# Performance work log

Measured on AMD Instinct MI355X. Metric: run time of the kernel, lower is better.

The kernel has to match this reference:

```python
import math
import jax
import jax.numpy as jnp
from jax import lax
import numpy as np

D_MODEL = 2048
BATCH = 2
SEQ = 8192
DEPTH = 2

F32 = jnp.float32
HEAD_DIM = 64
GROUP_WIDTH = D_MODEL // 4
D_MIX = 4 * GROUP_WIDTH
CONV_WIDTH = 3
RWKV_HEADS = GROUP_WIDTH // HEAD_DIM
RWKV_DECAY_RANK = 96
RWKV_A_RANK = 96
RWKV_GATE_RANK = 128
RWKV_GN_EPS = 64e-5
ATT_HEADS = GROUP_WIDTH // HEAD_DIM
ATT_KV_HEADS = max(1, ATT_HEADS // 4)
WINDOW = 128
ATT_BLOCK = 128
N_BUCKETS = 32
NEG_INF = -1e30
S5_CH = 16
S5_GROUPS = GROUP_WIDTH // S5_CH
S5_STATE = 64
N_EXPERT_GROUPS = 4
EXPERTS_PER_GROUP = 8
N_EXPERTS = N_EXPERT_GROUPS * EXPERTS_PER_GROUP
TOP_K = 2
D_EXPERT = D_MODEL // 4
MOE_BLOCK = 128
ALPHA = (2 * DEPTH) ** 0.25
BETA = (8 * DEPTH) ** -0.25
LN_EPS = 1e-5
RW_OFF = 3 * GROUP_WIDTH
RW_COLS = 3 * GROUP_WIDTH + RWKV_DECAY_RANK + RWKV_A_RANK + RWKV_GATE_RANK
ATT_OFF = RW_OFF + RW_COLS
ATT_Q = ATT_HEADS * HEAD_DIM
ATT_KV = ATT_KV_HEADS * HEAD_DIM
S5_OFF = ATT_OFF + ATT_Q + 2 * ATT_KV
N_IN = S5_OFF + GROUP_WIDTH


def layer_norm(x, gain=None, bias=None, eps=LN_EPS):
    x32 = x.astype(F32)
    mean = jnp.mean(x32, axis=-1, keepdims=True)
    var = jnp.mean(jnp.square(x32 - mean), axis=-1, keepdims=True)
    y = (x32 - mean) * lax.rsqrt(var + eps)
    if gain is not None:
        y = y * gain.astype(F32) + bias.astype(F32)
    return y


def ada_input(x, shift, scale):
    return (layer_norm(x) * (1.0 + scale[:, None, :]) + shift[:, None, :]).astype(x.dtype)


def short_conv_mixer(b_gate, c_gate, h, conv_w):
    z = c_gate * h
    z = lax.conv_general_dilated(z, conv_w[:, None, :].astype(z.dtype), window_strides=(1,),
                                 padding=[(CONV_WIDTH - 1, 0)],
                                 dimension_numbers=('NWC', 'WIO', 'NWC'),
                                 feature_group_count=z.shape[-1])
    return b_gate * z


def wkv7_scan(r, decay, k, v, a_vec, b_vec):
    Bsz, _, H, N = r.shape

    def step(state, inp):
        r_t, w_t, k_t, v_t, a_t, b_t = inp
        sa = jnp.einsum('bhvk,bhk->bhv', state, a_t)
        state = (state * w_t[:, :, None, :] + v_t[..., :, None] * k_t[..., None, :]
                 + sa[..., :, None] * b_t[..., None, :])
        return state, jnp.einsum('bhvk,bhk->bhv', state, r_t)

    xs = tuple(jnp.swapaxes(t, 0, 1) for t in (r, decay, k, v, a_vec, b_vec))
    _, ys = lax.scan(step, jnp.zeros((Bsz, H, N, N), F32), xs)
    return jnp.swapaxes(ys, 0, 1)


def rwkv7_mixer(cols, mu, w0, w2, a0, a2, g2, k_k, k_a, r_k, gn_g, gn_b):
    Bsz, S, _ = cols.shape
    G = GROUP_WIDTH
    p = cols.astype(F32)
    p_prev = jnp.pad(p, ((0, 0), (1, 0), (0, 0)))[:, :-1]
    p = p + (p_prev - p) * mu.astype(F32)
    r, k, v = p[..., :G], p[..., G:2 * G], p[..., 2 * G:3 * G]
    o = 3 * G
    w_lo = p[..., o:o + RWKV_DECAY_RANK]
    o += RWKV_DECAY_RANK
    a_lo = p[..., o:o + RWKV_A_RANK]
    o += RWKV_A_RANK
    g_lo = p[..., o:o + RWKV_GATE_RANK]
    w = -jax.nn.softplus(-(w0 + jnp.tanh(w_lo) @ w2)) - 0.5
    decay = jnp.exp(-jnp.exp(w))
    a = jax.nn.sigmoid(a0 + a_lo @ a2)
    g = jax.nn.sigmoid(g_lo) @ g2

    def heads(t):
        return t.reshape(Bsz, S, RWKV_HEADS, HEAD_DIM)

    kk = heads(k * k_k)
    kk = kk / jnp.maximum(jnp.sqrt(jnp.sum(kk * kk, axis=-1, keepdims=True)), 1e-12)
    k = k * (1.0 + (a - 1.0) * k_a)
    rh, kh, vh = heads(r), heads(k), heads(v)
    y = wkv7_scan(rh, heads(decay), kh, vh, -kk, kk * heads(a))
    mean = jnp.mean(y, axis=-1, keepdims=True)
    var = jnp.mean(jnp.square(y - mean), axis=-1, keepdims=True)
    y = ((y - mean) * lax.rsqrt(var + RWKV_GN_EPS)).reshape(Bsz, S, G) * gn_g + gn_b
    bonus = jnp.sum(rh * kh * r_k, axis=-1, keepdims=True) * vh
    return (y + bonus.reshape(Bsz, S, G)) * g


def t5_bucket(rel):
    n = jnp.maximum(rel, 0)
    max_exact = N_BUCKETS // 2
    n_f = jnp.maximum(n, 1).astype(F32)
    large = max_exact + (jnp.log(n_f / max_exact) / math.log(WINDOW / max_exact)
                         * (N_BUCKETS - max_exact)).astype(jnp.int32)
    return jnp.where(n < max_exact, n, jnp.minimum(large, N_BUCKETS - 1))


def swa_sink_attention(q, k, v, sinks, rel_bias):
    Bsz, S, _ = q.shape
    nb = S // ATT_BLOCK
    rep = ATT_HEADS // ATT_KV_HEADS
    qb = q.astype(F32).reshape(Bsz, nb, ATT_BLOCK, ATT_KV_HEADS, rep, HEAD_DIM)

    def with_prev(t):
        t = t.astype(F32).reshape(Bsz, nb, ATT_BLOCK, ATT_KV_HEADS, HEAD_DIM)
        prev = jnp.concatenate([jnp.zeros_like(t[:, :1]), t[:, :-1]], axis=1)
        return jnp.concatenate([prev, t], axis=2)

    kw, vw = with_prev(k), with_prev(v)
    scores = jnp.einsum('bnqgrd,bnkgd->bngrqk', qb, kw) * (HEAD_DIM ** -0.5)
    qi = jnp.arange(ATT_BLOCK)[:, None]
    kj = jnp.arange(2 * ATT_BLOCK)[None, :]
    rel = qi + ATT_BLOCK - kj
    bias = rel_bias.astype(F32)[t5_bucket(rel)]
    bias = jnp.transpose(bias, (2, 0, 1)).reshape(ATT_KV_HEADS, rep, ATT_BLOCK, 2 * ATT_BLOCK)
    key_pos = jnp.arange(nb)[:, None] * ATT_BLOCK + kj - ATT_BLOCK
    valid = ((rel >= 0) & (rel < WINDOW))[None] & (key_pos >= 0)[:, None, :]
    scores = jnp.where(valid[None, :, None, None], scores + bias, NEG_INF)
    sink = jnp.broadcast_to(sinks.astype(F32).reshape(1, 1, ATT_KV_HEADS, rep, 1, 1),
                            scores.shape[:-1] + (1,))
    probs = jax.nn.softmax(jnp.concatenate([scores, sink], axis=-1), axis=-1)[..., :-1]
    out = jnp.einsum('bngrqk,bnkgd->bnqgrd', probs, vw)
    return out.reshape(Bsz, S, ATT_Q)


def s5_mixer(u, lam_re, lam_im, log_dt, b_re, b_im, c_re, c_im, d_skip, glu_w, glu_b):
    Bsz, S, _ = u.shape
    u32 = u.astype(F32).reshape(Bsz, S, S5_GROUPS, S5_CH)
    lr, li = lam_re.astype(F32), lam_im.astype(F32)
    delta = jnp.exp(log_dt.astype(F32))[:, None]
    mag = jnp.exp(lr * delta)
    ab_re, ab_im = mag * jnp.cos(li * delta), mag * jnp.sin(li * delta)
    den = lr * lr + li * li
    z_re = ((ab_re - 1.0) * lr + ab_im * li) / den
    z_im = (ab_im * lr - (ab_re - 1.0) * li) / den
    br, bi = b_re.astype(F32), b_im.astype(F32)
    bb_re = z_re[..., None] * br - z_im[..., None] * bi
    bb_im = z_re[..., None] * bi + z_im[..., None] * br
    bu_re = jnp.einsum('gpc,bsgc->bsgp', bb_re, u32)
    bu_im = jnp.einsum('gpc,bsgc->bsgp', bb_im, u32)
    a_re = jnp.broadcast_to(ab_re, (1, S) + ab_re.shape)
    a_im = jnp.broadcast_to(ab_im, (1, S) + ab_im.shape)

    def combine(e1, e2):
        a1r, a1i, b1r, b1i = e1
        a2r, a2i, b2r, b2i = e2
        return (a2r * a1r - a2i * a1i, a2r * a1i + a2i * a1r,
                a2r * b1r - a2i * b1i + b2r, a2r * b1i + a2i * b1r + b2i)

    _, _, xr, xi = lax.associative_scan(combine, (a_re, a_im, bu_re, bu_im), axis=1)
    y = (jnp.einsum('gcp,bsgp->bsgc', c_re.astype(F32), xr)
         - jnp.einsum('gcp,bsgp->bsgc', c_im.astype(F32), xi)
         + d_skip.astype(F32) * u32)
    y = jax.nn.gelu(y.reshape(Bsz, S, GROUP_WIDTH))
    return y * jax.nn.sigmoid(y @ glu_w.astype(F32) + glu_b.astype(F32))


def hierarchical_moe(h, wg, bg, we, be, w1, w3, w2):
    Bsz, S, D = h.shape
    T = Bsz * S
    ht = h.reshape(T, D)
    h32 = ht.astype(F32)
    g_probs = jax.nn.softmax(h32 @ wg.astype(F32) + bg.astype(F32), axis=-1)
    g_val, g_idx = lax.top_k(g_probs, 1)
    e_logits = (h32 @ we.astype(F32) + be.astype(F32)).reshape(T, N_EXPERT_GROUPS, EXPERTS_PER_GROUP)
    e_logits = jnp.take_along_axis(e_logits, g_idx[:, :, None], axis=1)[:, 0]
    e_val, e_idx = lax.top_k(e_logits, TOP_K)
    weights = jax.nn.softmax(e_val, axis=-1) * g_val
    expert_id = g_idx * EXPERTS_PER_GROUP + e_idx
    n_assign = T * TOP_K
    n_rows = ((n_assign + N_EXPERTS * (MOE_BLOCK - 1) + MOE_BLOCK - 1) // MOE_BLOCK) * MOE_BLOCK
    n_blocks = n_rows // MOE_BLOCK
    flat_e = expert_id.reshape(n_assign)
    flat_tok = jnp.repeat(jnp.arange(T, dtype=jnp.int32), TOP_K)
    order = jnp.argsort(flat_e)
    se, stok, sw = flat_e[order], flat_tok[order], weights.reshape(n_assign)[order]
    counts = jnp.bincount(flat_e, length=N_EXPERTS)
    padded = ((counts + MOE_BLOCK - 1) // MOE_BLOCK) * MOE_BLOCK
    pad_end = jnp.cumsum(padded)
    pad_start = pad_end - padded
    raw_start = jnp.cumsum(counts) - counts
    dest = pad_start[se] + (jnp.arange(n_assign) - raw_start[se])
    row_tok = jnp.zeros((n_rows,), jnp.int32).at[dest].set(stok)
    block_expert = jnp.minimum(
        jnp.searchsorted(pad_end, jnp.arange(n_blocks) * MOE_BLOCK, side='right'), N_EXPERTS - 1)
    xb = ht[row_tok].reshape(n_blocks, MOE_BLOCK, D)

    def expert_block(args):
        xblk, e = args
        return (jax.nn.silu(xblk @ w1[e]) * (xblk @ w3[e])) @ w2[e]

    yr = lax.map(expert_block, (xb, block_expert)).reshape(n_rows, D)
    ya = yr[dest].astype(F32) * sw[:, None]
    return jax.ops.segment_sum(ya, stok, num_segments=T).reshape(Bsz, S, D)


def setup_inputs(seed: int = 0) -> dict:
    key = jax.random.key(seed)
    keys = jax.random.split(key, 48)
    counter = [0]

    def nxt():
        k = keys[counter[0]]
        counter[0] += 1
        return k

    def nrm(shape, scale):
        return jax.random.normal(nxt(), shape, F32) * scale

    def unif(shape, lo, hi):
        return jax.random.uniform(nxt(), shape, F32, lo, hi)

    L, D, G = DEPTH, D_MODEL, GROUP_WIDTH
    col_scale = np.ones((N_IN,), np.float32)
# ... rest of the reference not shown
```

## Files before the change

kernel.hip:

```cpp
#include <hip/hip_runtime.h>
#include <cstdio>
#include <cstdint>
namespace pg8 {
#define PG8_LAS __attribute__((address_space(3)))
typedef unsigned short bf16_t;
typedef short bf16x8 __attribute__((ext_vector_type(8)));
typedef float f32x4 __attribute__((ext_vector_type(4)));
typedef unsigned u32x4 __attribute__((ext_vector_type(4)));
constexpr int BM = 256, BK = 64, HALF = 128, HTB = HALF * BK * 2  , STAGE_BYTES = 8 * HTB, NXCD = 8, WGM = 8;

__host__ __device__ __forceinline__ int lds_byte(int r, int c) { const int st = (r >> 4) * 2 + (c >> 5), rr = r & 15, cc = c & 31, ob = rr * 64 + cc * 2; return st * 1024 + (ob ^ (((ob >> 9) & 1) << 5)); }
__host__ __device__ __forceinline__ void stage_rc(int b, int& R, int& C) { const int st = b / 1024, sb = b % 1024, swz = sb ^ (((sb >> 9) & 1) << 5); R = (st >> 1) * 16 + swz / 64; C = (st & 1) * 32 + (swz % 64) / 2; }
__host__ __device__ __forceinline__ int perm32(int rho) { const int n = rho >> 4, i = rho & 15; return 8 * (i >> 2) + 4 * n + (i & 3); }


struct Unit { int pm, pn, po; };
struct Gemm { const bf16_t* A; const bf16_t* Bt; int K; };

struct StaticOrder {
    int nM, nN, nwg, G, c;
    __device__ void init(int M, int N, int G_, int c_) { nM = M / BM; nN = N / BM; nwg = nM * nN; G = G_; c = c_; }
    __device__ bool next(int i, Unit& u) const {
        const long L = (long)i * G + c; if (L >= nwg) return false;
        int wgid = (int)L; { const int q = nwg / NXCD, r = nwg % NXCD, xcd = wgid % NXCD, off = wgid / NXCD; wgid = (xcd < r ? xcd * (q + 1) : r * (q + 1) + (xcd - r) * q) + off; }
// ... 320 lines not shown
constexpr int TSCR = 64 * 65 * 4;
DI void transpose_item(const float* W, int K, int N, bf16* WT, int k0, int n0, int drow0, LAS float* scr, int lane) {
    f32x4 r[16]; const int rs = lane >> 4, cj = 4 * (lane & 15);
#pragma unroll
    for (int i = 0; i < 16; ++i) r[i] = *(const GAS f32x4*)(W + (size_t)(k0 + 4 * i + rs) * N + n0 + cj);
#pragma unroll
    for (int i = 0; i < 16; ++i) { LAS float* d = scr + (4 * i + rs) * 65 + cj; d[0] = r[i].x; d[1] = r[i].y; d[2] = r[i].z; d[3] = r[i].w; }
    LDS_WAIT(); asm volatile("" ::: "memory");
    const int c = lane & 7;
#pragma unroll
    for (int j = 0; j < 8; ++j) { const int n = (lane >> 3) + 8 * j; const LAS float* q = scr + (8 * c) * 65 + n;
        v4u o; o.x = cvt_pk_bf16(q[0 * 65], q[1 * 65]); o.y = cvt_pk_bf16(q[2 * 65], q[3 * 65]); o.z = cvt_pk_bf16(q[4 * 65], q[5 * 65]); o.w = cvt_pk_bf16(q[6 * 65], q[7 * 65]);
        *(GAS v4u*)(WT + (size_t)(drow0 + n) * K + k0 + 8 * c) = o; }
    LDS_WAIT(); asm volatile("" ::: "memory");
}
DI void phase_wprep_a(KArgs A, const Frame& F, int l, int wid, int nw) {
    LAS float* scr = (LAS float*)(F.lds + RING_OFF + F.wave * TSCR);
    const int gw = wid, NGW = nw;
    { const float* W = A->in[I_WIN] + (size_t)l * D * NIN; bf16* WT = (bf16*)(A->ws + ws_win(l));
      constexpr int NB = NIN / 64, ITEMS = (D / 64) * NB;
      for (int it = gw; it < ITEMS; it += NGW) { const int kb = it / NB, nb = it % NB; transpose_item(W, D, NIN, WT, 64 * kb, 64 * nb, 64 * nb, scr, F.lane); }
      for (int i = gw * 64 + F.lane; i < (NINP - NIN) * D / 8; i += NGW * 64) *(GAS v4u*)(WT + (size_t)NIN * D + (size_t)i * 8) = (v4u){0u, 0u, 0u, 0u};
    }
    const int gt = wid * 64 + F.lane, NGT = nw * 64;
    { bf16* L0 = (bf16*)(A->ws + ws_lora(l)); bf16* L1 = L0 + 512 * 96; bf16* L2 = L1 + 512 * 96;
      const float* w2 = A->in[I_W2] + (size_t)l * 96 * 512; const float* a2 = A->in[I_A2] + (size_t)l * 96 * 512; const float* g2 = A->in[I_G2] + (size_t)l * 128 * 512;
      for (int i = gt; i < 512 * 96; i += NGT) { const int n = i / 96, k = i % 96; L0[i] = (bf16)(cvt_pk_bf16(w2[k * 512 + n], 0.f) & 0xffffu); L1[i] = (bf16)(cvt_pk_bf16(a2[k * 512 + n], 0.f) & 0xffffu); }
      for (int i = gt; i < 512 * 128; i += NGT) { const int n = i / 128, k = i % 128; L2[i] = (bf16)(cvt_pk_bf16(g2[k * 512 + n], 0.f) & 0xffffu); }
    }
    { unsigned char* sc = A->ws + ws_s5c(l);
      for (int i = gt; i < 32 * 64; i += NGT) { const int g = i >> 6;
          const float lr = A->in[I_LRE][l * 2048 + i], li = A->in[I_LIM][l * 2048 + i], dt = expf(A->in[I_LOGDT][l * 32 + g]);
          const float mag = expf(lr * dt), ar = mag * cosf(li * dt), ai = mag * sinf(li * dt);
          float pr = ar, pi = ai;
#pragma unroll
          for (int s = 0; s < 6; ++s) { const float nr = pr * pr - pi * pi, ni = 2.f * pr * pi; pr = nr; pi = ni; }
          ((f32x4*)(sc + S5C_LAM))[i] = (f32x4){ar, ai, pr, pi};
          const float den = lr * lr + li * li, zr = ((ar - 1.f) * lr + ai * li) / den, zi = (ai * lr - (ar - 1.f) * li) / den;
// ... 7 lines not shown
          cp[i] = (bf16)(cvt_pk_bf16(v, 0.f) & 0xffffu); }
    }
    {
        constexpr int NCG = 12288 / 256, ITEMS = NCG * KS_MOD, ROWS = D / KS_MOD;
        for (int it = gw; it < ITEMS; it += NGW) {
            const int ll = l, r = it, cg = r / KS_MOD, ks = r % KS_MOD, col = cg * 256 + 4 * F.lane;
            const float* wp = A->in[I_WADA] + ((size_t)ll * D + ks * ROWS) * 12288 + col; const float* cv = A->in[I_C] + ks * ROWS;
            f32x4 a0 = {0.f, 0.f, 0.f, 0.f}, a1 = {0.f, 0.f, 0.f, 0.f};
#pragma unroll 8
            for (int k = 0; k < ROWS; ++k) { const f32x4 w = *(const GAS f32x4*)(wp + (size_t)k * 12288); const float s0 = siluf_(cv[k]), s1 = siluf_(cv[D + k]); a0 += w * s0; a1 += w * s1; }
            float* mp = (float*)(A->ws + WS_MODP) + ((size_t)(ll * KS_MOD + ks) * 2) * 12288 + col;
            *(GAS f32x4*)mp = a0; *(GAS f32x4*)(mp + 12288) = a1;
        }
    }
}
DI void phase_wprep_b(KArgs A, const Frame& F, int l, int wv0, int nwv) {
    LAS float* scr = (LAS float*)(F.lds + RING_OFF + F.wave * TSCR);
    const int gw = F.blk * NWAVES + F.wave - wv0, NGW = nwv;
    if (gw < 0) return;
    constexpr int IT_O = (D / 64) * (D / 64), IT_G = (512 / 64) * (512 / 64), IT_13 = (D / 64) * (DEXP / 64), IT_2 = (DEXP / 64) * (D / 64);
    constexpr int TOTAL = IT_O + IT_G + NEXP * (2 * IT_13 + IT_2);
    for (int it = gw; it < TOTAL; it += NGW) {
        int r = it;
        if (r < IT_O) { const int nbk = D / 64, kb = r / nbk, nb = r % nbk; transpose_item(A->in[I_WOUT] + (size_t)l * D * D, D, D, (bf16*)(A->ws + WS_WOUT), 64 * kb, 64 * nb, 64 * nb, scr, F.lane); continue; } r -= IT_O;
        if (r < IT_G) { const int nbk = 512 / 64, kb = r / nbk, nb = r % nbk; transpose_item(A->in[I_GLUW] + (size_t)l * 512 * 512, 512, 512, (bf16*)(A->ws + WS_GLU), 64 * kb, 64 * nb, 64 * nb, scr, F.lane); continue; } r -= IT_G;
        const int e = r / (2 * IT_13 + IT_2); r %= (2 * IT_13 + IT_2);
        if (r < 2 * IT_13) { const int which = r / IT_13, rr = r % IT_13, nbk = DEXP / 64, kb = rr / nbk, nb = rr % nbk, n0 = 64 * nb;
            const float* W = A->in[which ? I_MW3 : I_MW1] + ((size_t)l * NEXP + e) * D * DEXP;
            const int drow0 = e * 1024 + (n0 >> 7) * 256 + which * 128 + (n0 & 127);
            transpose_item(W, D, DEXP, (bf16*)(A->ws + WS_W13), 64 * kb, n0, drow0, scr, F.lane); continue; }
        r -= 2 * IT_13;
        { const int nbk = D / 64, kb = r / nbk, nb = r % nbk; const float* W = A->in[I_MW2] + ((size_t)l * NEXP + e) * DEXP * D;
          transpose_item(W, DEXP, D, (bf16*)(A->ws + WS_W2), 64 * kb, 64 * nb, e * 2048 + 64 * nb, scr, F.lane); }
    }
// ... 116 lines not shown
    static constexpr bool PERM = true, AFTER_DRAIN = false;
    bf16* O; const float* roww;
    DI void operator()(const f32x4 (&acc)[2][2][4][2], const pg8::Unit& u, int wr, int wc, int fr, int fq) const {
        const int row0 = u.pm * 256 + wr * 64 + fr, col0 = u.po * 256 + wc * 32 + 8 * fq;
#pragma unroll
        for (int ai = 0; ai < 2; ++ai)
#pragma unroll
            for (int m = 0; m < 4; ++m) { const int row = row0 + ai * 128 + m * 16; const float s = roww[row]; bf16* rowp = O + (size_t)row * D + col0;
#pragma unroll
                for (int bj = 0; bj < 2; ++bj) { const f32x4 v0 = acc[ai][bj][m][0] * s, v1 = acc[ai][bj][m][1] * s;
                    v4u w; w.x = cvt_pk_bf16(v0[0], v0[1]); w.y = cvt_pk_bf16(v0[2], v0[3]); w.z = cvt_pk_bf16(v1[0], v1[1]); w.w = cvt_pk_bf16(v1[2], v1[3]);
                    *(GAS v4u*)(rowp + bj * 128) = w; } }
    }
};

DI void conv_part(KArgs A, const Frame& F, int l, int blk0, int nblk) {
    const bf16* P = (const bf16*)(A->ws + WS_P); bf16* Y = (bf16*)(A->ws + WS_YCAT); const float* cw = A->in[I_CONVW] + (size_t)l * 3 * GW;
    for (int i = (F.blk - blk0) * NT + F.tid; i < T * 64; i += nblk * NT) { const int t = i >> 6, c = (i & 63) * 8, ts = t & (SEQ - 1);
        const bf16* pr = P + (size_t)t * NINP + c;
        const v4u bg = *(const GAS v4u*)pr, c0 = *(const GAS v4u*)(pr + 512), h0 = *(const GAS v4u*)(pr + 1024);
        v4u c1 = {0u, 0u, 0u, 0u}, h1 = c1, c2 = c1, h2 = c1;
        if (ts >= 1) { c1 = *(const GAS v4u*)(pr - NINP + 512); h1 = *(const GAS v4u*)(pr - NINP + 1024); }
        if (ts >= 2) { c2 = *(const GAS v4u*)(pr - 2 * NINP + 512); h2 = *(const GAS v4u*)(pr - 2 * NINP + 1024); }
        const unsigned bgv[4] = {bg.x, bg.y, bg.z, bg.w}, c0v[4] = {c0.x, c0.y, c0.z, c0.w}, h0v[4] = {h0.x, h0.y, h0.z, h0.w}, c1v[4] = {c1.x, c1.y, c1.z, c1.w},
                       h1v[4] = {h1.x, h1.y, h1.z, h1.w}, c2v[4] = {c2.x, c2.y, c2.z, c2.w}, h2v[4] = {h2.x, h2.y, h2.z, h2.w};
        unsigned o[4];
#pragma unroll
        for (int k = 0; k < 4; ++k) {
            const float w0a = cw[c + 2 * k], w1a = cw[GW + c + 2 * k], w2a = cw[2 * GW + c + 2 * k], w0b = cw[c + 2 * k + 1], w1b = cw[GW + c + 2 * k + 1], w2b = cw[2 * GW + c + 2 * k + 1];
            const float ya = bf_lo(bgv[k]) * (w0a * bf_lo(c2v[k]) * bf_lo(h2v[k]) + w1a * bf_lo(c1v[k]) * bf_lo(h1v[k]) + w2a * bf_lo(c0v[k]) * bf_lo(h0v[k]));
            const float yb = bf_hi(bgv[k]) * (w0b * bf_hi(c2v[k]) * bf_hi(h2v[k]) + w1b * bf_hi(c1v[k]) * bf_hi(h1v[k]) + w2b * bf_hi(c0v[k]) * bf_hi(h0v[k]));
            o[k] = cvt_pk_bf16(ya, yb); }
        *(GAS v4u*)(Y + (size_t)t * D + c) = (v4u){o[0], o[1], o[2], o[3]}; }
// ... 67 lines not shown
    const v4u a = *(const GAS v4u*)cur; v4u b = {0u, 0u, 0u, 0u}; if (has_prev) b = *(const GAS v4u*)prv;
    const f32x4 m0 = *(const GAS f32x4*)mu, m1 = *(const GAS f32x4*)(mu + 4);
    const float av[8] = {bf_lo(a.x), bf_hi(a.x), bf_lo(a.y), bf_hi(a.y), bf_lo(a.z), bf_hi(a.z), bf_lo(a.w), bf_hi(a.w)};
    const float bv[8] = {bf_lo(b.x), bf_hi(b.x), bf_lo(b.y), bf_hi(b.y), bf_lo(b.z), bf_hi(b.z), bf_lo(b.w), bf_hi(b.w)};
    const float mv[8] = {m0.x, m0.y, m0.z, m0.w, m1.x, m1.y, m1.z, m1.w};
#pragma unroll
    for (int i = 0; i < 8; ++i) o[i] = av[i] + (bv[i] - av[i]) * mv[i];
}
DI void lerp4(const bf16* cur, const bf16* prv, bool has_prev, const float* mu, float (&o)[4]) {
    const v2u a = *(const GAS v2u*)cur; v2u b = {0u, 0u}; if (has_prev) b = *(const GAS v2u*)prv;
    const f32x4 m0 = *(const GAS f32x4*)mu;
    o[0] = bf_lo(a.x) + (bf_lo(b.x) - bf_lo(a.x)) * m0.x; o[1] = bf_hi(a.x) + (bf_hi(b.x) - bf_hi(a.x)) * m0.y;
    o[2] = bf_lo(a.y) + (bf_lo(b.y) - bf_lo(a.y)) * m0.z; o[3] = bf_hi(a.y) + (bf_hi(b.y) - bf_hi(a.y)) * m0.w;
}
constexpr size_t RWB = (size_t)T * GW;
DI void rwkv_prep_part(KArgs A, const Frame& F, int l, int blk0, int nblk) {
    const bf16* P = (const bf16*)(A->ws + WS_P); float* RW = (float*)(A->ws + WS_RW); f32x4* SC = (f32x4*)(A->ws + WS_RWSC);
    const bf16* L0 = (const bf16*)(A->ws + ws_lora(l)); const bf16* L1 = L0 + 512 * 96; const bf16* L2 = L1 + 512 * 96;
    const float* mu = A->in[I_MU] + (size_t)l * RW_COLS;
    const int lane = F.lane, fr = lane & 15, fq = lane >> 4;
    const int gw = (F.blk - blk0) * NWAVES + F.wave, NGW = nblk * NWAVES;
    for (int item = gw; item < (T / 16) * 8; item += NGW) {
        const int tg = item >> 3, h = item & 7, t = tg * 16 + fr; const bool hp = (t & (SEQ - 1)) != 0;
        const bf16* pc = P + (size_t)t * NINP + RW_OFF; const bf16* pp = pc - NINP;
        bf16x8 fw[3], fa[3], fg[4];
#pragma unroll
        for (int s = 0; s < 3; ++s) { float v[8]; const int c = 1536 + 32 * s + 8 * fq; lerp8(pc + c, pp + c, hp, mu + c, v);
            v4u o; o.x = cvt_pk_bf16(tanhf_(v[0]), tanhf_(v[1])); o.y = cvt_pk_bf16(tanhf_(v[2]), tanhf_(v[3])); o.z = cvt_pk_bf16(tanhf_(v[4]), tanhf_(v[5])); o.w = cvt_pk_bf16(tanhf_(v[6]), tanhf_(v[7])); fw[s] = as_frag(o); }
#pragma unroll
        for (int s = 0; s < 3; ++s) { float v[8]; const int c = 1632 + 32 * s + 8 * fq; lerp8(pc + c, pp + c, hp, mu + c, v);
            v4u o; o.x = cvt_pk_bf16(v[0], v[1]); o.y = cvt_pk_bf16(v[2], v[3]); o.z = cvt_pk_bf16(v[4], v[5]); o.w = cvt_pk_bf16(v[6], v[7]); fa[s] = as_frag(o); }
#pragma unroll
        for (int s = 0; s < 4; ++s) { float v[8]; const int c = 1728 + 32 * s + 8 * fq; lerp8(pc + c, pp + c, hp, mu + c, v);
            v4u o; o.x = cvt_pk_bf16(sigmoidf_(v[0]), sigmoidf_(v[1])); o.y = cvt_pk_bf16(sigmoidf_(v[2]), sigmoidf_(v[3])); o.z = cvt_pk_bf16(sigmoidf_(v[4]), sigmoidf_(v[5])); o.w = cvt_pk_bf16(sigmoidf_(v[6]), sigmoidf_(v[7])); fg[s] = as_frag(o); }
        float ss = 0.f;
#pragma unroll
        for (int nt = 0; nt < 4; ++nt) { const int c = 64 * h + 16 * nt + 4 * fq; float k4[4]; lerp4(pc + 512 + c, pp + 512 + c, hp, mu + 512 + c, k4);
            const f32x4 kkw = *(const GAS f32x4*)(A->in[I_KK] + l * GW + c);
#pragma unroll
            for (int i = 0; i < 4; ++i) { const float kq = k4[i] * kkw[i]; ss += kq * kq; } }
        ss += __shfl_xor(ss, 16); ss += __shfl_xor(ss, 32);
        const float inv = rcpf_(fmaxf(sqrtf(ss), 1e-12f));
        float br = 0.f, kr = 0.f, rkr = 0.f;
#pragma unroll 1
        for (int nt = 0; nt < 4; ++nt) { const int cb = 64 * h + 16 * nt, nrow = cb + fr;
            f32x4 aw = {0.f, 0.f, 0.f, 0.f}, ac = aw, ag = aw;
#pragma unroll
            for (int s = 0; s < 3; ++s) { aw = MFMA16(as_frag(*(const GAS v4u*)(L0 + nrow * 96 + 32 * s + 8 * fq)), fw[s], aw); ac = MFMA16(as_frag(*(const GAS v4u*)(L1 + nrow * 96 + 32 * s + 8 * fq)), fa[s], ac); }
#pragma unroll
            for (int s = 0; s < 4; ++s) ag = MFMA16(as_frag(*(const GAS v4u*)(L2 + nrow * 128 + 32 * s + 8 * fq)), fg[s], ag);
            const int c = cb + 4 * fq;
            float r4[4], k4[4], v4[4]; lerp4(pc + c, pp + c, hp, mu + c, r4); lerp4(pc + 512 + c, pp + 512 + c, hp, mu + 512 + c, k4); lerp4(pc + 1024 + c, pp + 1024 + c, hp, mu + 1024 + c, v4);
            const f32x4 w0 = *(const GAS f32x4*)(A->in[I_W0] + l * GW + c), a0 = *(const GAS f32x4*)(A->in[I_A0] + l * GW + c), kkw = *(const GAS f32x4*)(A->in[I_KK] + l * GW + c), kaw = *(const GAS f32x4*)(A->in[I_KA] + l * GW + c),
                        rkw = *(const GAS f32x4*)(A->in[I_RK] + l * GW + c);
            f32x4 o_wr, o_kp, o_de, o_v, o_g, o_al, o_be;
#pragma unroll
            for (int i = 0; i < 4; ++i) {
                const float x = -(w0[i] + aw[i]);
                const float sp = (x > 20.f) ? x : __logf(1.f + __expf(x));
                const float wv = -sp - 0.5f, de = __expf(-__expf(wv));
                const float a = sigmoidf_(a0[i] + ac[i]);
                const float kn = k4[i] * kkw[i] * inv, be = kn * a;
                const float kpv = k4[i] * (1.f + (a - 1.f) * kaw[i]);
                o_al[i] = -kn; o_be[i] = be; o_de[i] = de; o_wr[i] = de * r4[i]; o_kp[i] = kpv; o_v[i] = v4[i]; o_g[i] = ag[i];
                br += be * r4[i]; kr += kpv * r4[i]; rkr += r4[i] * kpv * rkw[i]; }
            const size_t o = (size_t)t * GW + c;
            *(GAS f32x4*)(RW + 1 * RWB + o) = o_de;
#define RW_ST16(k_, v_) *(GAS v2u*)((bf16*)(RW + (k_) * RWB) + o) = (v2u){cvt_pk_safe((v_)[0], (v_)[1]), cvt_pk_safe((v_)[2], (v_)[3])}
            RW_ST16(0, o_al); RW_ST16(2, o_wr); RW_ST16(3, o_kp); RW_ST16(4, o_be); RW_ST16(5, o_v); RW_ST16(6, o_g); }
#undef RW_ST16
        br += __shfl_xor(br, 16); br += __shfl_xor(br, 32); kr += __shfl_xor(kr, 16); kr += __shfl_xor(kr, 32); rkr += __shfl_xor(rkr, 16); rkr += __shfl_xor(rkr, 32);
        if (fq == 0) SC[(size_t)t * 8 + h] = (f32x4){br, kr, rkr, 0.f};
    }
}

template <bool FINAL>
DI void s5_pass(KArgs A, const Frame& F, int l, int blk0, int nblk) {
    const bf16* P = (const bf16*)(A->ws + WS_P); const unsigned char* sc = A->ws + ws_s5c(l);
    f32x2* E = (f32x2*)(A->ws + WS_S5E); const f32x2* X0 = (const f32x2*)(A->ws + WS_S5X); bf16* YS = (bf16*)(A->ws + WS_YS);
    const int lane = F.lane, fr = lane & 15, fq = lane >> 4;
    const int gw = (F.blk - blk0) * NWAVES + F.wave, NGW = nblk * NWAVES;
    constexpr int XP = 272;
    LAS unsigned char* xs = F.lds + RING_OFF + F.wave * (32 * XP);
    for (int item = gw; item < BATCH * 32 * 128; item += NGW) {
        const int b = item >> 12, g = (item >> 7) & 31, ch = item & 127, t0 = b * SEQ + 64 * ch;
        const f32x4 lam = ((const f32x4*)(sc + S5C_LAM))[g * 64 + lane];
        float bre[16], bim[16];
        { const f32x4* bp = (const f32x4*)((const float*)(sc + S5C_BB) + (size_t)(g * 64 + lane) * 32);
#pragma unroll
          for (int q = 0; q < 4; ++q) { const f32x4 a = bp[q], c = bp[4 + q]; bre[4 * q] = a.x; bre[4 * q + 1] = a.y; bre[4 * q + 2] = a.z; bre[4 * q + 3] = a.w; bim[4 * q] = c.x; bim[4 * q + 1] = c.y; bim[4 * q + 2] = c.z; bim[4 * q + 3] = c.w; } }
        const bf16* up = P + (size_t)(t0 + lane) * NINP + S5_OFF + 16 * g;
        const v4u u0 = *(const GAS v4u*)up, u1 = *(const GAS v4u*)(up + 8);
        const unsigned uw[8] = {u0.x, u0.y, u0.z, u0.w, u1.x, u1.y, u1.z, u1.w};
        float xr = 0.f, xi = 0.f;
        if (FINAL) { const f32x2 x0 = X0[(size_t)item * 64 + lane]; xr = x0.x; xi = x0.y; }
        bf16x8 cf[4];
// ... 488 lines not shown
#define REP_ST1 1
#define NREP(k) (1 + ((REPMASK >> (k)) & 1))
#define SEAM(k) do { if (IN(k) && IN((k) + 1)) { for (int br_ = 0; br_ < BARREP; ++br_) xcd_barrier(bar); } } while (0)
template <int l> DI void run_layer(KArgs A0, LAS unsigned char* lds, const XcdBarrier& bar, const int lo, const int hi) {
    KArgs A = A0; Frame F;
    {
        constexpr int p0 = l * NPH;

        for (int rep_ = 0; rep_ < NREP(0); ++rep_) { A = launder(A0); F = mkframe(lds); if (IN(p0 + 0) && l == 0) phase_wprep_a(A, F, l, F.blk * NWAVES + F.wave, F.G * NWAVES);
        if (NREP(0) > 1) __syncthreads(); } SEAM(p0 + 0);
        for (int rep_ = 0; rep_ < NREP(1); ++rep_) { A = launder(A0); F = mkframe(lds); if (IN(p0 + 1) && l == 0) phase_ln_in(A, F, l);
        if (NREP(1) > 1) __syncthreads(); } SEAM(p0 + 1);
        for (int rep_ = 0; rep_ < NREP(2); ++rep_) { A = launder(A0); F = mkframe(lds); if (IN(p0 + 2)) { pg8::Gemm g{(const bf16*)(A->ws + WS_H), (const bf16*)(A->ws + ws_win(l)), D}; pg8::StaticOrder S; S.init(T, NINP, F.G, F.blk);
            EpiP E{(bf16*)(A->ws + WS_P), NINP}; pg8::gemm_phase<EpiP, pg8::StaticOrder, true, true>(F.lds + RING_OFF, g, S, E); }
        if (NREP(2) > 1) __syncthreads(); } SEAM(p0 + 2);
        for (int rep_ = 0; rep_ < NREP(3); ++rep_) { A = launder(A0); F = mkframe(lds); if (IN(p0 + 3)) { for (int q_ = 0; q_ < REP_PREP; ++q_) rwkv_prep_part(A, F, l, 0, F.G); for (int q_ = 0; q_ < REP_S5A; ++q_) s5_pass<false>(A, F, l, 0, F.G); }
        if (NREP(3) > 1) __syncthreads(); } SEAM(p0 + 3);
        for (int rep_ = 0; rep_ < NREP(4); ++rep_) { A = launder(A0); F = mkframe(lds); if (IN(p0 + 4)) {
            if (F.blk < 8) s5_carry(A, F, l, 0);
            for (int q_ = 0; q_ < REP_ATT; ++q_) attn_part(A, F, l, 0, F.G, 0, 256);
            __syncthreads();
            { const int item = F.blk * NWAVES + F.wave; for (int q_ = 0; q_ < REP_ST1; ++q_) if (CKEN & 1) if (item < 2048) rwkv_chunk_stage1(A, F, item, (LAS float*)(F.lds + RING_OFF + F.wave * 16384)); } }
        if (NREP(4) > 1) __syncthreads(); } SEAM(p0 + 4);
        for (int rep_ = 0; rep_ < NREP(5); ++rep_) { A = launder(A0); F = mkframe(lds); if (IN(p0 + 5)) {
            if (F.blk < S2WG) { for (int r2_ = 0; r2_ < REP_S2; ++r2_) if (F.wave < 4) rwkv_chunk_stage2(A, F, F.blk, F.wave); }
            else if (CHUNK_Y_TO_Z && F.blk < 72) rwkv_scan(A, F, F.blk - 8);
            else { constexpr int B0 = CHUNK_Y_TO_Z ? 72 : S2WG; for (int q_ = 0; q_ < REP_S5C; ++q_) s5_pass<true>(A, F, l, B0, F.G - B0); for (int q_ = 0; q_ < REP_CONV; ++q_) conv_part(A, F, l, B0, F.G - B0); __syncthreads();
                for (int r4_ = 0; r4_ < REP4B; ++r4_) phase_wprep_b(A, F, l, B0 * NWAVES, (F.G - B0) * NWAVES);
                if (l + 1 < DEPTH) phase_wprep_a(A, F, l + 1, (F.blk - B0) * NWAVES + F.wave, (F.G - B0) * NWAVES); } }
        if (NREP(5) > 1) __syncthreads(); } SEAM(p0 + 5);
        for (int rep_ = 0; rep_ < NREP(6); ++rep_) { A = launder(A0); F = mkframe(lds); if (IN(p0 + 6)) {
            if (F.blk < 128) { pg8::Gemm g{(const bf16*)(A->ws + WS_YS), (const bf16*)(A->ws + WS_GLU), 512}; pg8::StaticOrder S; S.init(T, 512, 128, F.blk);
                EpiGlu E{(const bf16*)(A->ws + WS_YS), (bf16*)(A->ws + WS_YCAT), A->in[I_GLUB] + l * GW}; pg8::gemm_phase<EpiGlu, pg8::StaticOrder, true, true>(F.lds + RING_OFF, g, S, E); }
            else { for (int item = (F.blk - 128) * NWAVES + F.wave; item < 2048; item += (F.G - 128) * NWAVES) if (CKEN & 4) rwkv_chunk_stage3(A, F, item); } }
        if (NREP(6) > 1) __syncthreads(); } SEAM(p0 + 6);
        for (int rep_ = 0; rep_ < NREP(7); ++rep_) { A = launder(A0); F = mkframe(lds); if (IN(p0 + 7)) rwkv_post_part(A, F, l, 0, F.G);
        if (NREP(7) > 1) __syncthreads(); } SEAM(p0 + 7);
        for (int rep_ = 0; rep_ < NREP(8); ++rep_) { A = launder(A0); F = mkframe(lds); if (IN(p0 + 8)) { LAS float* g1p = (LAS float*)(F.lds + XTRA_OFF); stage_mod(A, g1p, l, 2, 1.f, F.tid); __syncthreads();
            pg8::Gemm g{(const bf16*)(A->ws + WS_YCAT), (const bf16*)(A->ws + WS_WOUT), D}; pg8::StaticOrder S; S.init(T, D, F.G, F.blk);
            const float* xin = (l == 0) ? A->in[I_X] : (const float*)A->out; EpiZ E{xin, (float*)(A->ws + WS_Z), g1p}; pg8::gemm_phase<EpiZ, pg8::StaticOrder, true, true>(F.lds + RING_OFF, g, S, E); }
        if (NREP(8) > 1) __syncthreads(); } SEAM(p0 + 8);
        for (int rep_ = 0; rep_ < NREP(9); ++rep_) { A = launder(A0); F = mkframe(lds); if (IN(p0 + 9)) phase_ln2(A, F, l);
        if (NREP(9) > 1) __syncthreads(); } SEAM(p0 + 9);
        for (int rep_ = 0; rep_ < NREP(10); ++rep_) { A = launder(A0); F = mkframe(lds); if (IN(p0 + 10)) phase_router(A, F, l);
        if (NREP(10) > 1) __syncthreads(); } SEAM(p0 + 10);
        for (int rep_ = 0; rep_ < NREP(11); ++rep_) { A = launder(A0); F = mkframe(lds); if (IN(p0 + 11)) phase_dispatch(A, F);
        if (NREP(11) > 1) __syncthreads(); } SEAM(p0 + 11);
        for (int rep_ = 0; rep_ < NREP(12); ++rep_) { A = launder(A0); F = mkframe(lds); if (IN(p0 + 12)) { const int* te = (const int*)(A->ws + WS_MISC + MI_TILEE); pg8::Gemm g{(const bf16*)(A->ws + WS_XB), (const bf16*)(A->ws + WS_W13), D};
            pg8::GroupedOrder S{te[MAXTILES], 4, F.G, F.blk, te}; EpiMoeA E{(bf16*)(A->ws + WS_HMID)}; pg8::gemm_phase<EpiMoeA, pg8::GroupedOrder, true, true>(F.lds + RING_OFF, g, S, E); }
        if (NREP(12) > 1) __syncthreads(); } SEAM(p0 + 12);
        for (int rep_ = 0; rep_ < NREP(13); ++rep_) { A = launder(A0); F = mkframe(lds); if (IN(p0 + 13)) { const int* te = (const int*)(A->ws + WS_MISC + MI_TILEE); pg8::Gemm g{(const bf16*)(A->ws + WS_HMID), (const bf16*)(A->ws + WS_W2), DEXP};
// ... 55 lines not shown
```

Before: 3.722 ms.

## Stage RWKV LoRA weights in LDS, split waves across phases, reschedule GLU/stage3

The RWKV prep pass now assigns one head per block and stages that head's LoRA weights, mixing coefficients and per-channel parameters in LDS, replacing repeated global loads. Inputs are loaded up front and all lerps are done in one unified loop. In phase 5, waves 0-3 of each block run the S5 pass, the conv and the small weight prep, while waves 4-7 run the big weight transposes concurrently; the block-wide syncthreads there is removed. Stage3 of the RWKV chunk now runs alone on all blocks, and the GLU GEMM is moved into the post phase beside rwkv_post on separate blocks. This trades phase balance and LDS footprint for fewer global reads and better overlap.

Measured after the change: 3.595 ms. 1.04x faster.

```diff
diff --git a/kernel.hip b/kernel.hip
--- a/kernel.hip
+++ b/kernel.hip
@@ -358,14 +358,15 @@
         *(GAS v4u*)(WT + (size_t)(drow0 + n) * K + k0 + 8 * c) = o; }
     LDS_WAIT(); asm volatile("" ::: "memory");
 }
-DI void phase_wprep_a(KArgs A, const Frame& F, int l, int wid, int nw) {
+DI void phase_wprep_a(KArgs A, const Frame& F, int l, int wid, int nw, int parts = 3) {
     LAS float* scr = (LAS float*)(F.lds + RING_OFF + F.wave * TSCR);
     const int gw = wid, NGW = nw;
-    { const float* W = A->in[I_WIN] + (size_t)l * D * NIN; bf16* WT = (bf16*)(A->ws + ws_win(l));
+    if (parts & 1) { const float* W = A->in[I_WIN] + (size_t)l * D * NIN; bf16* WT = (bf16*)(A->ws + ws_win(l));
       constexpr int NB = NIN / 64, ITEMS = (D / 64) * NB;
       for (int it = gw; it < ITEMS; it += NGW) { const int kb = it / NB, nb = it % NB; transpose_item(W, D, NIN, WT, 64 * kb, 64 * nb, 64 * nb, scr, F.lane); }
       for (int i = gw * 64 + F.lane; i < (NINP - NIN) * D / 8; i += NGW * 64) *(GAS v4u*)(WT + (size_t)NIN * D + (size_t)i * 8) = (v4u){0u, 0u, 0u, 0u};
     }
+    if (!(parts & 2)) return;
     const int gt = wid * 64 + F.lane, NGT = nw * 64;
     { bf16* L0 = (bf16*)(A->ws + ws_lora(l)); bf16* L1 = L0 + 512 * 96; bf16* L2 = L1 + 512 * 96;
       const float* w2 = A->in[I_W2] + (size_t)l * 96 * 512; const float* a2 = A->in[I_A2] + (size_t)l * 96 * 512; const float* g2 = A->in[I_G2] + (size_t)l * 128 * 512;
@@ -403,10 +404,8 @@
         }
     }
 }
-DI void phase_wprep_b(KArgs A, const Frame& F, int l, int wv0, int nwv) {
+DI void phase_wprep_b(KArgs A, const Frame& F, int l, int gw, int NGW) {
     LAS float* scr = (LAS float*)(F.lds + RING_OFF + F.wave * TSCR);
-    const int gw = F.blk * NWAVES + F.wave - wv0, NGW = nwv;
-    if (gw < 0) return;
     constexpr int IT_O = (D / 64) * (D / 64), IT_G = (512 / 64) * (512 / 64), IT_13 = (D / 64) * (DEXP / 64), IT_2 = (DEXP / 64) * (D / 64);
     constexpr int TOTAL = IT_O + IT_G + NEXP * (2 * IT_13 + IT_2);
     for (int it = gw; it < TOTAL; it += NGW) {
@@ -553,9 +552,9 @@
     }
 };
 
-DI void conv_part(KArgs A, const Frame& F, int l, int blk0, int nblk) {
+DI void conv_part(KArgs A, const Frame& F, int l, int gw, int NGW) {
     const bf16* P = (const bf16*)(A->ws + WS_P); bf16* Y = (bf16*)(A->ws + WS_YCAT); const float* cw = A->in[I_CONVW] + (size_t)l * 3 * GW;
-    for (int i = (F.blk - blk0) * NT + F.tid; i < T * 64; i += nblk * NT) { const int t = i >> 6, c = (i & 63) * 8, ts = t & (SEQ - 1);
+    for (int i = gw * 64 + F.lane; i < T * 64; i += NGW * 64) { const int t = i >> 6, c = (i & 63) * 8, ts = t & (SEQ - 1);
         const bf16* pr = P + (size_t)t * NINP + c;
         const v4u bg = *(const GAS v4u*)pr, c0 = *(const GAS v4u*)(pr + 512), h0 = *(const GAS v4u*)(pr + 1024);
         v4u c1 = {0u, 0u, 0u, 0u}, h1 = c1, c2 = c1, h2 = c1;
@@ -653,45 +652,68 @@
     o[2] = bf_lo(a.y) + (bf_lo(b.y) - bf_lo(a.y)) * m0.z; o[3] = bf_hi(a.y) + (bf_hi(b.y) - bf_hi(a.y)) * m0.w;
 }
 constexpr size_t RWB = (size_t)T * GW;
+constexpr int RP_L0 = 0, RP_L1 = 64 * 208, RP_L2 = 2 * 64 * 208, RP_PRM = RP_L2 + 64 * 272, RP_MUL = RP_PRM + 2048, RP_END = RP_MUL + 1280;
 DI void rwkv_prep_part(KArgs A, const Frame& F, int l, int blk0, int nblk) {
     const bf16* P = (const bf16*)(A->ws + WS_P); float* RW = (float*)(A->ws + WS_RW); f32x4* SC = (f32x4*)(A->ws + WS_RWSC);
     const bf16* L0 = (const bf16*)(A->ws + ws_lora(l)); const bf16* L1 = L0 + 512 * 96; const bf16* L2 = L1 + 512 * 96;
     const float* mu = A->in[I_MU] + (size_t)l * RW_COLS;
-    const int lane = F.lane, fr = lane & 15, fq = lane >> 4;
-    const int gw = (F.blk - blk0) * NWAVES + F.wave, NGW = nblk * NWAVES;
-    for (int item = gw; item < (T / 16) * 8; item += NGW) {
-        const int tg = item >> 3, h = item & 7, t = tg * 16 + fr; const bool hp = (t & (SEQ - 1)) != 0;
+    const int lane = F.lane, fr = lane & 15, fq = lane >> 4, h = (F.blk - blk0) & 7;
+    LAS unsigned char* lb = F.lds + RING_OFF;
+    for (int i = F.tid; i < 64 * 12; i += NT) { const int r = i / 12, p = i % 12;
+        *(LAS v4u*)(lb + RP_L0 + r * 208 + 16 * p) = *(const GAS v4u*)(L0 + (size_t)(64 * h + r) * 96 + 8 * p); *(LAS v4u*)(lb + RP_L1 + r * 208 + 16 * p) = *(const GAS v4u*)(L1 + (size_t)(64 * h + r) * 96 + 8 * p); }
+    for (int i = F.tid; i < 64 * 16; i += NT) { const int r = i >> 4, p = i & 15; *(LAS v4u*)(lb + RP_L2 + r * 272 + 16 * p) = *(const GAS v4u*)(L2 + (size_t)(64 * h + r) * 128 + 8 * p); }
+    { LAS float* prm = (LAS float*)(lb + RP_PRM);
+      if (F.tid < 64) { const int c = 64 * h + F.tid; prm[F.tid] = A->in[I_W0][l * GW + c]; prm[64 + F.tid] = A->in[I_A0][l * GW + c]; prm[128 + F.tid] = A->in[I_KK][l * GW + c]; prm[192 + F.tid] = A->in[I_KA][l * GW + c];
+          prm[256 + F.tid] = A->in[I_RK][l * GW + c]; prm[320 + F.tid] = mu[c]; prm[384 + F.tid] = mu[512 + c]; prm[448 + F.tid] = mu[1024 + c]; }
+      if (F.tid >= 128 && F.tid < 128 + 320) ((LAS float*)(lb + RP_MUL))[F.tid - 128] = mu[1536 + F.tid - 128]; }
+    __syncthreads();
+    const LAS float* prm = (const LAS float*)(lb + RP_PRM); const LAS float* mul = (const LAS float*)(lb + RP_MUL);
+#pragma unroll 1
+    for (int j = 0; j < 4; ++j) {
+        const int tg = ((F.blk - blk0) >> 3) + 32 * (F.wave + 8 * j), t = tg * 16 + fr; const bool hp = (t & (SEQ - 1)) != 0;
         const bf16* pc = P + (size_t)t * NINP + RW_OFF; const bf16* pp = pc - NINP;
-        bf16x8 fw[3], fa[3], fg[4];
-#pragma unroll
-        for (int s = 0; s < 3; ++s) { float v[8]; const int c = 1536 + 32 * s + 8 * fq; lerp8(pc + c, pp + c, hp, mu + c, v);
-            v4u o; o.x = cvt_pk_bf16(tanhf_(v[0]), tanhf_(v[1])); o.y = cvt_pk_bf16(tanhf_(v[2]), tanhf_(v[3])); o.z = cvt_pk_bf16(tanhf_(v[4]), tanhf_(v[5])); o.w = cvt_pk_bf16(tanhf_(v[6]), tanhf_(v[7])); fw[s] = as_frag(o); }
-#pragma unroll
-        for (int s = 0; s < 3; ++s) { float v[8]; const int c = 1632 + 32 * s + 8 * fq; lerp8(pc + c, pp + c, hp, mu + c, v);
-            v4u o; o.x = cvt_pk_bf16(v[0], v[1]); o.y = cvt_pk_bf16(v[2], v[3]); o.z = cvt_pk_bf16(v[4], v[5]); o.w = cvt_pk_bf16(v[6], v[7]); fa[s] = as_frag(o); }
-#pragma unroll
-        for (int s = 0; s < 4; ++s) { float v[8]; const int c = 1728 + 32 * s + 8 * fq; lerp8(pc + c, pp + c, hp, mu + c, v);
-            v4u o; o.x = cvt_pk_bf16(sigmoidf_(v[0]), sigmoidf_(v[1])); o.y = cvt_pk_bf16(sigmoidf_(v[2]), sigmoidf_(v[3])); o.z = cvt_pk_bf16(sigmoidf_(v[4]), sigmoidf_(v[5])); o.w = cvt_pk_bf16(sigmoidf_(v[6]), sigmoidf_(v[7])); fg[s] = as_frag(o); }
+        v4u la[10], lp[10]; v2u xa[3][4], xb[3][4];
+#pragma unroll
+        for (int s2 = 0; s2 < 10; ++s2) { const int c = 1536 + 32 * s2 + 8 * fq; la[s2] = *(const GAS v4u*)(pc + c); lp[s2] = (v4u){0u, 0u, 0u, 0u}; if (hp) lp[s2] = *(const GAS v4u*)(pp + c); }
+#pragma unroll
+        for (int q = 0; q < 3; ++q)
+#pragma unroll
+            for (int nt = 0; nt < 4; ++nt) { const int c = 512 * q + 64 * h + 16 * nt + 4 * fq; xa[q][nt] = *(const GAS v2u*)(pc + c); xb[q][nt] = (v2u){0u, 0u}; if (hp) xb[q][nt] = *(const GAS v2u*)(pp + c); }
+        bf16x8 fx[10];
+#pragma unroll
+        for (int s2 = 0; s2 < 10; ++s2) { const f32x4 m0 = *(const LAS f32x4*)(mul + 32 * s2 + 8 * fq), m1 = *(const LAS f32x4*)(mul + 32 * s2 + 8 * fq + 4);
+            const v4u a = la[s2], b = lp[s2];
+            float v[8] = {bf_lo(a.x), bf_hi(a.x), bf_lo(a.y), bf_hi(a.y), bf_lo(a.z), bf_hi(a.z), bf_lo(a.w), bf_hi(a.w)};
+            const float bv[8] = {bf_lo(b.x), bf_hi(b.x), bf_lo(b.y), bf_hi(b.y), bf_lo(b.z), bf_hi(b.z), bf_lo(b.w), bf_hi(b.w)};
+            const float mv[8] = {m0.x, m0.y, m0.z, m0.w, m1.x, m1.y, m1.z, m1.w};
+#pragma unroll
+            for (int i = 0; i < 8; ++i) { v[i] = v[i] + (bv[i] - v[i]) * mv[i]; if (s2 < 3) v[i] = tanhf_(v[i]); else if (s2 >= 6) v[i] = sigmoidf_(v[i]); }
+            v4u o; o.x = cvt_pk_bf16(v[0], v[1]); o.y = cvt_pk_bf16(v[2], v[3]); o.z = cvt_pk_bf16(v[4], v[5]); o.w = cvt_pk_bf16(v[6], v[7]); fx[s2] = as_frag(o); }
+        f32x4 r4[4], k4[4], v4[4];
+#pragma unroll
+        for (int nt = 0; nt < 4; ++nt) {
+#define RP_LERP(dst_, q_) do { const f32x4 m_ = *(const LAS f32x4*)(prm + 320 + 64 * (q_) + 16 * nt + 4 * fq); const v2u a_ = xa[q_][nt], b_ = xb[q_][nt]; \
+            dst_ = (f32x4){bf_lo(a_.x) + (bf_lo(b_.x) - bf_lo(a_.x)) * m_.x, bf_hi(a_.x) + (bf_hi(b_.x) - bf_hi(a_.x)) * m_.y, bf_lo(a_.y) + (bf_lo(b_.y) - bf_lo(a_.y)) * m_.z, bf_hi(a_.y) + (bf_hi(b_.y) - bf_hi(a_.y)) * m_.w}; } while (0)
+            RP_LERP(r4[nt], 0); RP_LERP(k4[nt], 1); RP_LERP(v4[nt], 2);
+#undef RP_LERP
+        }
         float ss = 0.f;
 #pragma unroll
-        for (int nt = 0; nt < 4; ++nt) { const int c = 64 * h + 16 * nt + 4 * fq; float k4[4]; lerp4(pc + 512 + c, pp + 512 + c, hp, mu + 512 + c, k4);
-            const f32x4 kkw = *(const GAS f32x4*)(A->in[I_KK] + l * GW + c);
-#pragma unroll
-            for (int i = 0; i < 4; ++i) { const float kq = k4[i] * kkw[i]; ss += kq * kq; } }
+        for (int nt = 0; nt < 4; ++nt) { const f32x4 kkw = *(const LAS f32x4*)(prm + 128 + 16 * nt + 4 * fq);
+#pragma unroll
+            for (int i = 0; i < 4; ++i) { const float kq = k4[nt][i] * kkw[i]; ss += kq * kq; } }
         ss += __shfl_xor(ss, 16); ss += __shfl_xor(ss, 32);
         const float inv = rcpf_(fmaxf(sqrtf(ss), 1e-12f));
         float br = 0.f, kr = 0.f, rkr = 0.f;
-#pragma unroll 1
-        for (int nt = 0; nt < 4; ++nt) { const int cb = 64 * h + 16 * nt, nrow = cb + fr;
+#pragma unroll
+        for (int nt = 0; nt < 4; ++nt) { const int row = 16 * nt + fr;
             f32x4 aw = {0.f, 0.f, 0.f, 0.f}, ac = aw, ag = aw;
 #pragma unroll
-            for (int s = 0; s < 3; ++s) { aw = MFMA16(as_frag(*(const GAS v4u*)(L0 + nrow * 96 + 32 * s + 8 * fq)), fw[s], aw); ac = MFMA16(as_frag(*(const GAS v4u*)(L1 + nrow * 96 + 32 * s + 8 * fq)), fa[s], ac); }
-#pragma unroll
-            for (int s = 0; s < 4; ++s) ag = MFMA16(as_frag(*(const GAS v4u*)(L2 + nrow * 128 + 32 * s + 8 * fq)), fg[s], ag);
-            const int c = cb + 4 * fq;
-            float r4[4], k4[4], v4[4]; lerp4(pc + c, pp + c, hp, mu + c, r4); lerp4(pc + 512 + c, pp + 512 + c, hp, mu + 512 + c, k4); lerp4(pc + 1024 + c, pp + 1024 + c, hp, mu + 1024 + c, v4);
-            const f32x4 w0 = *(const GAS f32x4*)(A->in[I_W0] + l * GW + c), a0 = *(const GAS f32x4*)(A->in[I_A0] + l * GW + c), kkw = *(const GAS f32x4*)(A->in[I_KK] + l * GW + c), kaw = *(const GAS f32x4*)(A->in[I_KA] + l * GW + c),
-                        rkw = *(const GAS f32x4*)(A->in[I_RK] + l * GW + c);
+            for (int s2 = 0; s2 < 3; ++s2) { aw = MFMA16(as_frag(*(const LAS v4u*)(lb + RP_L0 + row * 208 + 64 * s2 + 16 * fq)), fx[s2], aw); ac = MFMA16(as_frag(*(const LAS v4u*)(lb + RP_L1 + row * 208 + 64 * s2 + 16 * fq)), fx[3 + s2], ac); }
+#pragma unroll
+            for (int s2 = 0; s2 < 4; ++s2) ag = MFMA16(as_frag(*(const LAS v4u*)(lb + RP_L2 + row * 272 + 64 * s2 + 16 * fq)), fx[6 + s2], ag);
+            const int cl = 16 * nt + 4 * fq, c = 64 * h + cl;
+            const f32x4 w0 = *(const LAS f32x4*)(prm + cl), a0 = *(const LAS f32x4*)(prm + 64 + cl), kkw = *(const LAS f32x4*)(prm + 128 + cl), kaw = *(const LAS f32x4*)(prm + 192 + cl), rkw = *(const LAS f32x4*)(prm + 256 + cl);
             f32x4 o_wr, o_kp, o_de, o_v, o_g, o_al, o_be;
 #pragma unroll
             for (int i = 0; i < 4; ++i) {
@@ -699,10 +721,10 @@
                 const float sp = (x > 20.f) ? x : __logf(1.f + __expf(x));
                 const float wv = -sp - 0.5f, de = __expf(-__expf(wv));
                 const float a = sigmoidf_(a0[i] + ac[i]);
-                const float kn = k4[i] * kkw[i] * inv, be = kn * a;
-                const float kpv = k4[i] * (1.f + (a - 1.f) * kaw[i]);
-                o_al[i] = -kn; o_be[i] = be; o_de[i] = de; o_wr[i] = de * r4[i]; o_kp[i] = kpv; o_v[i] = v4[i]; o_g[i] = ag[i];
-                br += be * r4[i]; kr += kpv * r4[i]; rkr += r4[i] * kpv * rkw[i]; }
+                const float kn = k4[nt][i] * kkw[i] * inv, be = kn * a;
+                const float kpv = k4[nt][i] * (1.f + (a - 1.f) * kaw[i]);
+                o_al[i] = -kn; o_be[i] = be; o_de[i] = de; o_wr[i] = de * r4[nt][i]; o_kp[i] = kpv; o_v[i] = v4[nt][i]; o_g[i] = ag[i];
+                br += be * r4[nt][i]; kr += kpv * r4[nt][i]; rkr += r4[nt][i] * kpv * rkw[i]; }
             const size_t o = (size_t)t * GW + c;
             *(GAS f32x4*)(RW + 1 * RWB + o) = o_de;
 #define RW_ST16(k_, v_) *(GAS v2u*)((bf16*)(RW + (k_) * RWB) + o) = (v2u){cvt_pk_safe((v_)[0], (v_)[1]), cvt_pk_safe((v_)[2], (v_)[3])}
@@ -711,14 +733,14 @@
         br += __shfl_xor(br, 16); br += __shfl_xor(br, 32); kr += __shfl_xor(kr, 16); kr += __shfl_xor(kr, 32); rkr += __shfl_xor(rkr, 16); rkr += __shfl_xor(rkr, 32);
         if (fq == 0) SC[(size_t)t * 8 + h] = (f32x4){br, kr, rkr, 0.f};
     }
+    __syncthreads();
 }
 
 template <bool FINAL>
-DI void s5_pass(KArgs A, const Frame& F, int l, int blk0, int nblk) {
+DI void s5_pass(KArgs A, const Frame& F, int l, int gw, int NGW) {
     const bf16* P = (const bf16*)(A->ws + WS_P); const unsigned char* sc = A->ws + ws_s5c(l);
     f32x2* E = (f32x2*)(A->ws + WS_S5E); const f32x2* X0 = (const f32x2*)(A->ws + WS_S5X); bf16* YS = (bf16*)(A->ws + WS_YS);
     const int lane = F.lane, fr = lane & 15, fq = lane >> 4;
-    const int gw = (F.blk - blk0) * NWAVES + F.wave, NGW = nblk * NWAVES;
     constexpr int XP = 272;
     LAS unsigned char* xs = F.lds + RING_OFF + F.wave * (32 * XP);
     for (int item = gw; item < BATCH * 32 * 128; item += NGW) {
@@ -1237,7 +1259,7 @@
         for (int rep_ = 0; rep_ < NREP(2); ++rep_) { A = launder(A0); F = mkframe(lds); if (IN(p0 + 2)) { pg8::Gemm g{(const bf16*)(A->ws + WS_H), (const bf16*)(A->ws + ws_win(l)), D}; pg8::StaticOrder S; S.init(T, NINP, F.G, F.blk);
             EpiP E{(bf16*)(A->ws + WS_P), NINP}; pg8::gemm_phase<EpiP, pg8::StaticOrder, true, true>(F.lds + RING_OFF, g, S, E); }
         if (NREP(2) > 1) __syncthreads(); } SEAM(p0 + 2);
-        for (int rep_ = 0; rep_ < NREP(3); ++rep_) { A = launder(A0); F = mkframe(lds); if (IN(p0 + 3)) { for (int q_ = 0; q_ < REP_PREP; ++q_) rwkv_prep_part(A, F, l, 0, F.G); for (int q_ = 0; q_ < REP_S5A; ++q_) s5_pass<false>(A, F, l, 0, F.G); }
+        for (int rep_ = 0; rep_ < NREP(3); ++rep_) { A = launder(A0); F = mkframe(lds); if (IN(p0 + 3)) { for (int q_ = 0; q_ < REP_PREP; ++q_) rwkv_prep_part(A, F, l, 0, F.G); for (int q_ = 0; q_ < REP_S5A; ++q_) s5_pass<false>(A, F, l, F.blk * NWAVES + F.wave, F.G * NWAVES); }
         if (NREP(3) > 1) __syncthreads(); } SEAM(p0 + 3);
         for (int rep_ = 0; rep_ < NREP(4); ++rep_) { A = launder(A0); F = mkframe(lds); if (IN(p0 + 4)) {
             if (F.blk < 8) s5_carry(A, F, l, 0);
@@ -1248,16 +1270,22 @@
         for (int rep_ = 0; rep_ < NREP(5); ++rep_) { A = launder(A0); F = mkframe(lds); if (IN(p0 + 5)) {
             if (F.blk < S2WG) { for (int r2_ = 0; r2_ < REP_S2; ++r2_) if (F.wave < 4) rwkv_chunk_stage2(A, F, F.blk, F.wave); }
             else if (CHUNK_Y_TO_Z && F.blk < 72) rwkv_scan(A, F, F.blk - 8);
-            else { constexpr int B0 = CHUNK_Y_TO_Z ? 72 : S2WG; for (int q_ = 0; q_ < REP_S5C; ++q_) s5_pass<true>(A, F, l, B0, F.G - B0); for (int q_ = 0; q_ < REP_CONV; ++q_) conv_part(A, F, l, B0, F.G - B0); __syncthreads();
-                for (int r4_ = 0; r4_ < REP4B; ++r4_) phase_wprep_b(A, F, l, B0 * NWAVES, (F.G - B0) * NWAVES);
-                if (l + 1 < DEPTH) phase_wprep_a(A, F, l + 1, (F.blk - B0) * NWAVES + F.wave, (F.G - B0) * NWAVES); } }
+            else { constexpr int B0 = S2WG; const int nb = F.G - B0;
+                if (F.wave < 4) { const int cw = (F.blk - B0) * 4 + F.wave, NCW = nb * 4;
+                    for (int q_ = 0; q_ < REP_S5C; ++q_) s5_pass<true>(A, F, l, cw, NCW); for (int q_ = 0; q_ < REP_CONV; ++q_) conv_part(A, F, l, cw, NCW);
+                    if (l + 1 < DEPTH) phase_wprep_a(A, F, l + 1, cw, NCW, 2); }
+                else { const int mw = (F.blk - B0) * 4 + F.wave - 4, NMW = nb * 4;
+                    for (int r4_ = 0; r4_ < REP4B; ++r4_) phase_wprep_b(A, F, l, mw, NMW);
+                    if (l + 1 < DEPTH) phase_wprep_a(A, F, l + 1, mw, NMW, 1); } } }
         if (NREP(5) > 1) __syncthreads(); } SEAM(p0 + 5);
         for (int rep_ = 0; rep_ < NREP(6); ++rep_) { A = launder(A0); F = mkframe(lds); if (IN(p0 + 6)) {
-            if (F.blk < 128) { pg8::Gemm g{(const bf16*)(A->ws + WS_YS), (const bf16*)(A->ws + WS_GLU), 512}; pg8::StaticOrder S; S.init(T, 512, 128, F.blk);
+            const int item = F.blk * NWAVES + F.wave; if (item < 2048) rwkv_chunk_stage3(A, F, item); }
+        if (NREP(6) > 1) __syncthreads(); } SEAM(p0 + 6);
+        for (int rep_ = 0; rep_ < NREP(7); ++rep_) { A = launder(A0); F = mkframe(lds); if (IN(p0 + 7)) {
+            constexpr int GLUWG = 64;
+            if (F.blk < GLUWG) { pg8::Gemm g{(const bf16*)(A->ws + WS_YS), (const bf16*)(A->ws + WS_GLU), 512}; pg8::StaticOrder S; S.init(T, 512, GLUWG, F.blk);
                 EpiGlu E{(const bf16*)(A->ws + WS_YS), (bf16*)(A->ws + WS_YCAT), A->in[I_GLUB] + l * GW}; pg8::gemm_phase<EpiGlu, pg8::StaticOrder, true, true>(F.lds + RING_OFF, g, S, E); }
-            else { for (int item = (F.blk - 128) * NWAVES + F.wave; item < 2048; item += (F.G - 128) * NWAVES) if (CKEN & 4) rwkv_chunk_stage3(A, F, item); } }
-        if (NREP(6) > 1) __syncthreads(); } SEAM(p0 + 6);
-        for (int rep_ = 0; rep_ < NREP(7); ++rep_) { A = launder(A0); F = mkframe(lds); if (IN(p0 + 7)) rwkv_post_part(A, F, l, 0, F.G);
+            else rwkv_post_part(A, F, l, GLUWG, F.G - GLUWG); }
         if (NREP(7) > 1) __syncthreads(); } SEAM(p0 + 7);
         for (int rep_ = 0; rep_ < NREP(8); ++rep_) { A = launder(A0); F = mkframe(lds); if (IN(p0 + 8)) { LAS float* g1p = (LAS float*)(F.lds + XTRA_OFF); stage_mod(A, g1p, l, 2, 1.f, F.tid); __syncthreads();
             pg8::Gemm g{(const bf16*)(A->ws + WS_YCAT), (const bf16*)(A->ws + WS_WOUT), D}; pg8::StaticOrder S; S.init(T, D, F.G, F.blk);
```
